# Optimization experiments

Hardware: AMD Instinct MI355X
Metric: run time of the kernel (lower is better)

The kernel has to match this reference:

```python
"""Two-layer hybrid decoder trunk with parallel head-group token mixing.

Each layer runs a macaron SwiGLU FFN pair around one parallel token-mixing sub-layer:
  x = x + 1/2 * SwiGLU_1(RMSNorm(x))
  h = RMSNorm(x); p = h @ W_in   (one combined projection, columns split among head groups)
    group A (8 ch-groups, 512 ch): Conformer conv module: GLU -> causal depthwise conv(31) -> LayerNorm -> swish
    group B (8 heads, 512 ch):     chunked causal spatial gating: u * (tril(W_s) v_chunk + b), chunks of 128
    group C (16 q heads / 4 kv heads, 1024 ch): sliding-window(128) GQA with per-head sinks, partial rotary
  x = x + concat(A, B, C) @ W_out
  x = x + 1/2 * SwiGLU_2(RMSNorm(x))
Final RMSNorm.

Inputs: x (BATCH, SEQ, D_MODEL) float32, positions (BATCH, SEQ) int32, per-layer weights stacked on a
leading DEPTH axis. Output: (BATCH, SEQ, D_MODEL).
"""
import jax, jax.numpy as jnp
from jax import lax

D_MODEL = 2048
BATCH = 4
SEQ = 4096
DEPTH = 2

D_MIX = D_MODEL
HEAD_DIM = 64
N_Q_HEADS = 16
N_KV_HEADS = 4
GQ = N_Q_HEADS // N_KV_HEADS
WINDOW = 128
ATTN_BLOCK = 128
ROT_DIM = HEAD_DIM // 4
ROPE_THETA = 500000.0
CONV_GROUPS = 8
CONV_CH = CONV_GROUPS * HEAD_DIM
CONV_WIDTH = 31
SGU_HEADS = 8
SGU_CH = SGU_HEADS * HEAD_DIM
SGU_CHUNK = 128
D_FF = 5632
FFN_RESIDUAL_WEIGHT = 0.5
NORM_EPS = 1e-5

Q_END = N_Q_HEADS * HEAD_DIM
K_END = Q_END + N_KV_HEADS * HEAD_DIM
V_END = K_END + N_KV_HEADS * HEAD_DIM
CONV_END = V_END + 2 * CONV_CH
IN_COLS = CONV_END + 2 * SGU_CH


def rms_norm(x, g):
    xf = x.astype(jnp.float32)
    y = xf * lax.rsqrt(jnp.mean(xf * xf, axis=-1, keepdims=True) + NORM_EPS)
    return (y * g.astype(jnp.float32)).astype(x.dtype)


def layer_norm(x, g, b):
    xf = x.astype(jnp.float32)
    mu = jnp.mean(xf, axis=-1, keepdims=True)
    xc = xf - mu
    y = xc * lax.rsqrt(jnp.mean(xc * xc, axis=-1, keepdims=True) + NORM_EPS)
    return (y * g.astype(jnp.float32) + b.astype(jnp.float32)).astype(x.dtype)


def swiglu(h, w_in, w_out):
    gu = h @ w_in
    return (jax.nn.silu(gu[..., :D_FF]) * gu[..., D_FF:]) @ w_out


def rope_tables(positions):
    inv_freq = 1.0 / (ROPE_THETA ** (jnp.arange(0, ROT_DIM, 2, dtype=jnp.float32) / ROT_DIM))
    ang = positions.astype(jnp.float32)[..., None] * inv_freq
    return jnp.cos(ang), jnp.sin(ang)


def apply_partial_rope(t, cos, sin):
    half = ROT_DIM // 2
    t1 = t[..., :half].astype(jnp.float32)
    t2 = t[..., half:ROT_DIM].astype(jnp.float32)
    c = cos[:, :, None, :]
    s = sin[:, :, None, :]
    rot = jnp.concatenate([t1 * c - t2 * s, t2 * c + t1 * s], axis=-1).astype(t.dtype)
    return jnp.concatenate([rot, t[..., ROT_DIM:]], axis=-1)


def sliding_window_attention(q, k, v, sinks):
    B, S = q.shape[0], q.shape[1]
    nb = S // ATTN_BLOCK
    qb = q.reshape(B, nb, ATTN_BLOCK, N_KV_HEADS, GQ, HEAD_DIM)

    def with_prev(t):
        tb = t.reshape(B, nb, ATTN_BLOCK, N_KV_HEADS, HEAD_DIM)
        prev = jnp.concatenate([jnp.zeros_like(tb[:, :1]), tb[:, :-1]], axis=1)
        return jnp.concatenate([prev, tb], axis=2)

    kk, vv = with_prev(k), with_prev(v)
    scores = jnp.einsum('bnqhgd,bnkhd->bnhgqk', qb, kk).astype(jnp.float32) * (HEAD_DIM ** -0.5)
    qi = jnp.arange(ATTN_BLOCK)[:, None]
    kj = jnp.arange(2 * ATTN_BLOCK)[None, :]
    dist = qi + ATTN_BLOCK - kj
    band = (dist >= 0) & (dist < WINDOW)
    kpos = jnp.arange(nb)[:, None, None] * ATTN_BLOCK + kj[None] - ATTN_BLOCK
    mask = band[None] & (kpos >= 0)
    scores = jnp.where(mask[None, :, None, None], scores, jnp.float32(-1e30))
    s = sinks.astype(jnp.float32).reshape(N_KV_HEADS, GQ)[None, None, :, :, None, None]
    m = jnp.maximum(jnp.max(scores, axis=-1, keepdims=True), s)
    p = jnp.exp(scores - m)
    p = p / (jnp.sum(p, axis=-1, keepdims=True) + jnp.exp(s - m))
    out = jnp.einsum('bnhgqk,bnkhd->bnqhgd', p.astype(v.dtype), vv)
    return out.reshape(B, S, N_Q_HEADS * HEAD_DIM)


def conv_module(a, dw_w, dw_b, ln_g, ln_b):
    h = a[..., :CONV_CH] * jax.nn.sigmoid(a[..., CONV_CH:])
    hp = jnp.pad(h, ((0, 0), (CONV_WIDTH - 1, 0), (0, 0)))
    y = lax.conv_general_dilated(hp, dw_w[:, None, :].astype(h.dtype), window_strides=(1,),
                                 padding='VALID', dimension_numbers=('NWC', 'WIO', 'NWC'),
                                 feature_group_count=CONV_CH) + dw_b
    return jax.nn.silu(layer_norm(y, ln_g, ln_b))


def spatial_gating(a, ln_g, ln_b, w_s, b_s):
    B, S = a.shape[0], a.shape[1]
    u = a[..., :SGU_CH]
    v = layer_norm(a[..., SGU_CH:], ln_g, ln_b)
    vb = v.reshape(B, S // SGU_CHUNK, SGU_CHUNK, SGU_HEADS, HEAD_DIM)
    causal = jnp.tril(jnp.ones((SGU_CHUNK, SGU_CHUNK), dtype=bool))
    ws = jnp.where(causal[None], w_s, jnp.zeros_like(w_s))
    mixed = jnp.einsum('hts,bnshd->bnthd', ws, vb) + b_s.T[None, None, :, :, None]
    return u * mixed.reshape(B, S, SGU_CH)


def setup_inputs(seed: int = 0) -> dict:
    key = jax.random.key(seed)
    ks = jax.random.split(key, 24)
    L, D, F = DEPTH, D_MODEL, D_FF
    nrm = lambda k, shape, scale: jax.random.normal(k, shape, jnp.float32) * scale
    gain = lambda k, shape: 1.0 + 0.05 * jax.random.normal(k, shape, jnp.float32)
    x = jax.random.normal(ks[0], (BATCH, SEQ, D), jnp.float32)
    offs = jax.random.randint(ks[1], (BATCH, 1), 0, 1024, dtype=jnp.int32)
    positions = (jnp.arange(SEQ, dtype=jnp.int32)[None, :] + offs).astype(jnp.int32)
    return {
        'x': x,
        'positions': positions,
        'norm_ffn1': gain(ks[2], (L, D)),
        'ffn1_w_in': nrm(ks[3], (L, D, 2 * F), D ** -0.5),
        'ffn1_w_out': nrm(ks[4], (L, F, D), F ** -0.5),
        'norm_mix': gain(ks[5], (L, D)),
        'w_in': nrm(ks[6], (L, D, IN_COLS), D ** -0.5),
        'conv_dw_w': nrm(ks[7], (L, CONV_WIDTH, CONV_CH), CONV_WIDTH ** -0.5),
        'conv_dw_b': nrm(ks[8], (L, CONV_CH), 0.02),
        'conv_ln_g': gain(ks[9], (L, CONV_CH)),
        'conv_ln_b': nrm(ks[10], (L, CONV_CH), 0.02),
        'sgu_ln_g': gain(ks[11], (L, SGU_CH)),
        'sgu_ln_b': nrm(ks[12], (L, SGU_CH), 0.02),
        'sgu_w': nrm(ks[13], (L, SGU_HEADS, SGU_CHUNK, SGU_CHUNK), SGU_CHUNK ** -0.5),
        'sgu_b': 1.0 + 0.1 * jax.random.normal(ks[14], (L, SGU_HEADS, SGU_CHUNK), jnp.float32),
        'attn_sinks': nrm(ks[15], (L, N_Q_HEADS), 0.5),
        'w_out': nrm(ks[16], (L, D_MIX, D), D_MIX ** -0.5),
        'norm_ffn2': gain(ks[17], (L, D)),
        'ffn2_w_in': nrm(ks[18], (L, D, 2 * F), D ** -0.5),
        'ffn2_w_out': nrm(ks[19], (L, F, D), F ** -0.5),
        'final_norm': gain(ks[20], (D,)),
    }


def reference(x, positions, norm_ffn1, ffn1_w_in, ffn1_w_out, norm_mix, w_in, conv_dw_w, conv_dw_b,
              conv_ln_g, conv_ln_b, sgu_ln_g, sgu_ln_b, sgu_w, sgu_b, attn_sinks, w_out,
              norm_ffn2, ffn2_w_in, ffn2_w_out, final_norm):
    B, S = x.shape[0], x.shape[1]
    cos, sin = rope_tables(positions)
    for l in range(DEPTH):
        h = rms_norm(x, norm_ffn1[l])
        x = x + FFN_RESIDUAL_WEIGHT * swiglu(h, ffn1_w_in[l], ffn1_w_out[l])
        h = rms_norm(x, norm_mix[l])
        p = h @ w_in[l]
        q = apply_partial_rope(p[..., :Q_END].reshape(B, S, N_Q_HEADS, HEAD_DIM), cos, sin)
        k = apply_partial_rope(p[..., Q_END:K_END].reshape(B, S, N_KV_HEADS, HEAD_DIM), cos, sin)
        v = p[..., K_END:V_END].reshape(B, S, N_KV_HEADS, HEAD_DIM)
        attn = sliding_window_attention(q, k, v, attn_sinks[l])
        conv = conv_module(p[..., V_END:CONV_END], conv_dw_w[l], conv_dw_b[l],
                           conv_ln_g[l], conv_ln_b[l])
        sgu = spatial_gating(p[..., CONV_END:], sgu_ln_g[l], sgu_ln_b[l],
                             sgu_w[l], sgu_b[l])
        x = x + jnp.concatenate([attn, conv, sgu], axis=-1) @ w_out[l]
        h = rms_norm(x, norm_ffn2[l])
        x = x + FFN_RESIDUAL_WEIGHT * swiglu(h, ffn2_w_in[l], ffn2_w_out[l])
    return rms_norm(x, final_norm)
```

## Files before the change

kernel.hip:

```cpp
#include <hip/hip_runtime.h>
#include <hip/hip_cooperative_groups.h>
#include <cstdio>
#include <cstdint>
namespace cg = cooperative_groups;
namespace pg8 {
#define PG8_LAS __attribute__((address_space(3)))
typedef unsigned short bf16_t;
typedef short bf16x8 __attribute__((ext_vector_type(8)));
typedef float f32x4 __attribute__((ext_vector_type(4)));
typedef unsigned u32x4 __attribute__((ext_vector_type(4)));
constexpr int BM = 256, BK = 64, HALF = 128, HTB = HALF * BK * 2  , STAGE_BYTES = 8 * HTB, NXCD = 8, WGM = 8;

__host__ __device__ __forceinline__ int lds_byte(int r, int c) { const int st = (r >> 4) * 2 + (c >> 5), rr = r & 15, cc = c & 31, ob = rr * 64 + cc * 2; return st * 1024 + (ob ^ (((ob >> 9) & 1) << 5)); }
__host__ __device__ __forceinline__ void stage_rc(int b, int& R, int& C) { const int st = b / 1024, sb = b % 1024, swz = sb ^ (((sb >> 9) & 1) << 5); R = (st >> 1) * 16 + swz / 64; C = (st & 1) * 32 + (swz % 64) / 2; }
__host__ __device__ __forceinline__ int perm32(int rho) { const int n = rho >> 4, i = rho & 15; return 8 * (i >> 2) + 4 * n + (i & 3); }

struct Unit { int pm, pn; };
struct Gemm { const bf16_t* A; const bf16_t* Bt; int M, N, K; };

struct StaticOrder {
    int nM, nN, nwg, G, c;
    __host__ __device__ void init(int M, int N, int G_, int c_) { nM = M / BM; nN = N / BM; nwg = nM * nN; G = G_; c = c_; }
    __host__ __device__ bool next(int i, Unit& u) const {
        const long L = (long)i * G + c; if (L >= nwg) return false;
        int wgid = (int)L; { const int q = nwg / NXCD, r = nwg % NXCD, xcd = wgid % NXCD, off = wgid / NXCD; wgid = (xcd < r ? xcd * (q + 1) : r * (q + 1) + (xcd - r) * q) + off; }
        const int nig = WGM * nN, gid = wgid / nig, fm = gid * WGM, gsz = (nM - fm) < WGM ? (nM - fm) : WGM;
        u.pm = fm + ((wgid % nig) % gsz); u.pn = (wgid % nig) / gsz; return true;
    }
    __device__ __forceinline__ void a_ready(const Unit&) const {}
    __device__ __forceinline__ void done(const Unit&) const {}
};

__device__ __forceinline__ unsigned cvt_pk_bf16(float lo, float hi) { unsigned r; asm volatile("v_cvt_pk_bf16_f32 %0, %1, %2" : "=v"(r) : "v"(lo), "v"(hi)); return r; }
typedef float f32x2 __attribute__((ext_vector_type(2)));
template <class Epi, class Sched, bool ALIGN_EPI = false, bool SP2 = false>
__device__ __forceinline__ void gemm_phase(PG8_LAS unsigned char* lds, const Gemm g, const Sched& S, const Epi& E) {
    int tid_ = threadIdx.x; asm volatile("" : "+v"(tid_));
    const int tid = tid_, wid = __builtin_amdgcn_readfirstlane(tid >> 6), lane = tid & 63, wr = wid >> 2, wc = wid & 3, fr = lane & 15, fq = lane >> 4;
    const int K = g.K, nt = K / BK;
    unsigned voffA[2], voffB[2];
#pragma unroll
    for (int i = 0; i < 2; ++i) { int R, C; stage_rc(tid * 16 + i * 8192, R, C); const int Rb = Epi::PERM ? ((R & ~31) + perm32(R & 31)) : R;
        voffA[i] = (unsigned)(R * K + C) * 2u; voffB[i] = (unsigned)(Rb * K + C) * 2u; }
    const size_t kstep = (size_t)(BK * 2);
    const size_t hstep = (size_t)HALF * K * 2;
    const size_t tstep = 2 * hstep;
    const unsigned ldsw = (unsigned)wid * 1024u;
    const int aoff = lds_byte(wr * 64 + fr, fq * 8), boff = lds_byte(wc * 32 + fr, fq * 8);
#define PG8_SA(b, h) (((b) * 2 + (h)) * HTB)
#define PG8_SB(b, h) ((4 + (b) * 2 + (h)) * HTB)
#define PG8_STAGE(bufoff, gbase, voff) do { _Pragma("unroll") for (int _i = 0; _i < 2; ++_i) \
        __builtin_amdgcn_global_load_lds((const unsigned*)((const char*)(gbase) + (voff)[_i]), (PG8_LAS unsigned*)(lds + (bufoff) + ldsw + _i * 8192), 16, 0, 0); } while (0)
#define PG8_LDA(dst, b, h) do { _Pragma("unroll") for (int m = 0; m < 4; ++m) _Pragma("unroll") for (int k = 0; k < 2; ++k) dst[m][k] = *(const PG8_LAS bf16x8*)(lds + PG8_SA(b, h) + aoff + m * 2048 + k * 1024); } while (0)
#define PG8_LDB(dst, b, h) do { _Pragma("unroll") for (int n = 0; n < 2; ++n) _Pragma("unroll") for (int k = 0; k < 2; ++k) dst[n][k] = *(const PG8_LAS bf16x8*)(lds + PG8_SB(b, h) + boff + n * 2048 + k * 1024); } while (0)
#define PG8_MMA(ai, bj, At, Bt) do { __builtin_amdgcn_s_setprio(1); _Pragma("unroll") for (int m = 0; m < 4; ++m) _Pragma("unroll") for (int n = 0; n < 2; ++n) _Pragma("unroll") for (int k = 0; k < 2; ++k) \
        acc[ai][bj][m][n] = __builtin_amdgcn_mfma_f32_16x16x32_bf16(Bt[n][k], At[m][k], acc[ai][bj][m][n], 0, 0, 0); __builtin_amdgcn_s_setprio(0); } while (0)
#define PG8_WAIT_V(n) asm volatile("s_waitcnt vmcnt(" #n ")" ::: "memory")
#define PG8_WAIT_L(n) asm volatile("s_waitcnt lgkmcnt(" #n ")" ::: "memory")
#define PG8_BAR __builtin_amdgcn_s_barrier()
#define PG8_SCHED __builtin_amdgcn_sched_barrier(0)
    Unit cur, nxt; int ui = 0;
    if (!S.next(0, cur)) return;
    f32x4 acc[2][2][4][2];
#pragma unroll
    for (int a = 0; a < 2; ++a)
#pragma unroll
        for (int b = 0; b < 2; ++b)
#pragma unroll
            for (int m = 0; m < 4; ++m)
#pragma unroll
                for (int n = 0; n < 2; ++n) acc[a][b][m][n] = (f32x4){0.f, 0.f, 0.f, 0.f};
    bf16x8 At[4][2], B0[2][2], B1[2][2];
    const char* cA = (const char*)g.A + (size_t)cur.pm * tstep; const char* cB = (const char*)g.Bt + (size_t)cur.pn * tstep;
    S.a_ready(cur);
    if constexpr (SP2) {
        PG8_STAGE(PG8_SB(0, 0), cB, voffB); PG8_STAGE(PG8_SB(0, 1), cB + hstep, voffB); PG8_STAGE(PG8_SA(0, 0), cA, voffA); PG8_STAGE(PG8_SA(0, 1), cA + hstep, voffA);
        if (wr == 1) PG8_BAR;
        PG8_WAIT_V(2); PG8_BAR;
        PG8_STAGE(PG8_SB(1, 0), cB + kstep, voffB); PG8_STAGE(PG8_SA(1, 0), cA + kstep, voffA); PG8_STAGE(PG8_SB(1, 1), cB + hstep + kstep, voffB);
        PG8_WAIT_V(6); PG8_BAR;
    } else {
        PG8_STAGE(PG8_SB(0, 0), cB, voffB); PG8_STAGE(PG8_SA(0, 0), cA, voffA); PG8_STAGE(PG8_SB(0, 1), cB + hstep, voffB); PG8_STAGE(PG8_SA(0, 1), cA + hstep, voffA);
        if (wr == 1) PG8_BAR;
        PG8_WAIT_V(4); PG8_BAR;
        PG8_STAGE(PG8_SB(1, 0), cB + kstep, voffB); PG8_STAGE(PG8_SA(1, 0), cA + kstep, voffA); PG8_STAGE(PG8_SB(1, 1), cB + hstep + kstep, voffB);
        PG8_WAIT_V(6); PG8_BAR;
    }
    for (;;) {
        const bool has_next = S.next(ui + 1, nxt);
        const char* nA = has_next ? (const char*)g.A + (size_t)nxt.pm * tstep : cA; const char* nB = has_next ? (const char*)g.Bt + (size_t)nxt.pn * tstep : cB;
        for (int t = 0; t < nt; t += 2) {
            const bool last = (t == nt - 2);
            const char* a1 = cA + (size_t)(t + 1) * kstep;
            const char* a2 = last ? nA : cA + (size_t)(t + 2) * kstep; const char* b2 = last ? nB : cB + (size_t)(t + 2) * kstep;
            const char* a3 = a2 + kstep; const char* b3 = b2 + kstep;
            if (last && has_next) S.a_ready(nxt);
            if constexpr (SP2) {
            PG8_LDB(B0, 0, 0); PG8_LDB(B1, 0, 1); PG8_SCHED; PG8_LDA(At, 0, 0); PG8_STAGE(PG8_SA(1, 1), a1 + hstep, voffA);
            PG8_WAIT_V(8); PG8_WAIT_L(0); PG8_BAR; PG8_MMA(0, 0, At, B0); PG8_MMA(0, 1, At, B1); PG8_BAR; PG8_SCHED;
            PG8_LDA(At, 0, 1); PG8_STAGE(PG8_SB(0, 0), b2, voffB); PG8_STAGE(PG8_SB(0, 1), b2 + hstep, voffB); PG8_STAGE(PG8_SA(0, 0), a2, voffA);
            PG8_WAIT_V(8); PG8_WAIT_L(0); PG8_BAR; PG8_MMA(1, 0, At, B0); PG8_MMA(1, 1, At, B1); PG8_BAR; PG8_SCHED;
            PG8_LDB(B0, 1, 0); PG8_LDB(B1, 1, 1); PG8_SCHED; PG8_LDA(At, 1, 0); PG8_STAGE(PG8_SA(0, 1), a2 + hstep, voffA);
            PG8_WAIT_V(8); PG8_WAIT_L(0); PG8_BAR; PG8_MMA(0, 0, At, B0); PG8_MMA(0, 1, At, B1); PG8_BAR; PG8_SCHED;
            PG8_LDA(At, 1, 1); PG8_STAGE(PG8_SB(1, 0), b3, voffB); PG8_STAGE(PG8_SB(1, 1), b3 + hstep, voffB); PG8_STAGE(PG8_SA(1, 0), a3, voffA);
            PG8_WAIT_V(8); PG8_WAIT_L(0); PG8_BAR; PG8_MMA(1, 0, At, B0); PG8_MMA(1, 1, At, B1); PG8_BAR; PG8_SCHED;
            } else {
            PG8_LDB(B0, 0, 0); PG8_SCHED; PG8_LDA(At, 0, 0); PG8_STAGE(PG8_SA(1, 1), a1 + hstep, voffA);
            PG8_WAIT_L(8); PG8_BAR; PG8_WAIT_L(0); PG8_MMA(0, 0, At, B0); PG8_BAR; PG8_SCHED;
            PG8_LDB(B1, 0, 1); PG8_STAGE(PG8_SB(0, 0), b2, voffB);
            PG8_BAR; PG8_WAIT_L(0); PG8_MMA(0, 1, At, B1); PG8_BAR;
            PG8_LDA(At, 0, 1); PG8_STAGE(PG8_SA(0, 0), a2, voffA);
            PG8_BAR; PG8_WAIT_L(0); PG8_MMA(1, 0, At, B0); PG8_BAR; PG8_SCHED;
            PG8_STAGE(PG8_SB(0, 1), b2 + hstep, voffB);
            PG8_WAIT_V(6); PG8_BAR; PG8_MMA(1, 1, At, B1); PG8_BAR;
            PG8_LDB(B0, 1, 0); PG8_SCHED; PG8_LDA(At, 1, 0); PG8_STAGE(PG8_SA(0, 1), a2 + hstep, voffA);
            PG8_WAIT_L(8); PG8_BAR; PG8_WAIT_L(0); PG8_MMA(0, 0, At, B0); PG8_BAR; PG8_SCHED;
            PG8_LDB(B1, 1, 1); PG8_STAGE(PG8_SB(1, 0), b3, voffB);
            PG8_BAR; PG8_WAIT_L(0); PG8_MMA(0, 1, At, B1); PG8_BAR;
            PG8_LDA(At, 1, 1); PG8_STAGE(PG8_SA(1, 0), a3, voffA);
            PG8_BAR; PG8_WAIT_L(0); PG8_MMA(1, 0, At, B0); PG8_BAR; PG8_SCHED;
            PG8_STAGE(PG8_SB(1, 1), b3 + hstep, voffB);
            PG8_WAIT_V(6); PG8_BAR; PG8_MMA(1, 1, At, B1); PG8_BAR;
            }
        }
        if constexpr (ALIGN_EPI) { if (wr == 0) PG8_BAR; }
        if constexpr (!Epi::AFTER_DRAIN) { E(acc, cur, wr, wc, fr, fq); S.done(cur); }
        if (!has_next) break;
#pragma unroll
        for (int a = 0; a < 2; ++a)
#pragma unroll
            for (int b = 0; b < 2; ++b)
#pragma unroll
                for (int m = 0; m < 4; ++m)
#pragma unroll
                    for (int n = 0; n < 2; ++n) acc[a][b][m][n] = (f32x4){0.f, 0.f, 0.f, 0.f};
        cur = nxt; cA = nA; cB = nB; ++ui;
        if constexpr (ALIGN_EPI) { if (wr == 1) PG8_BAR; }
    }
    PG8_WAIT_V(0);
    if constexpr (!ALIGN_EPI) { if (wr == 0) PG8_BAR; }
    PG8_BAR;
    if constexpr (Epi::AFTER_DRAIN) { E.fused(acc, cur, wr, wc, fr, fq, lds, wid, lane); S.done(cur); }
#undef PG8_SA
#undef PG8_SB
#undef PG8_STAGE
#undef PG8_LDA
#undef PG8_LDB
#undef PG8_MMA
#undef PG8_WAIT_V
#undef PG8_WAIT_L
#undef PG8_BAR
#undef PG8_SCHED
}
}

#define LAS __attribute__((address_space(3)))
typedef unsigned short bf16;
typedef unsigned v4u __attribute__((ext_vector_type(4)));
typedef unsigned v2u __attribute__((ext_vector_type(2)));
typedef float f32x4 __attribute__((ext_vector_type(4)));
typedef short bf16x8 __attribute__((ext_vector_type(8)));
typedef LAS unsigned char* ldsp;

constexpr int M = 16384, D = 2048, FF = 5632, NFF = 2 * FF, NIN = 3584, PW = 3072, SEQ = 4096;
constexpr float EPS = 1e-5f, LOG2E = 1.4426950408889634f;
constexpr int NTHREADS = 512, NWAVES = 8;
constexpr int LDS_BYTES = 147456;

constexpr size_t MiB = 1u << 20;
constexpr size_t WS_SS = 1 * MiB;
constexpr size_t WS_CS = 2 * MiB;
constexpr size_t WS_W = 4 * MiB;
constexpr size_t WL_F1I = 0, WL_F1O = 44 * MiB, WL_IN = 66 * MiB, WL_OUT = 80 * MiB, WL_F2I = 88 * MiB, WL_F2O = 132 * MiB, WL_SIZE = 154 * MiB;
constexpr size_t WS_XB = WS_W + 2 * WL_SIZE;
constexpr size_t WS_ACT = WS_XB + 64 * MiB;
constexpr size_t WS_P = WS_ACT, WS_MX = WS_ACT + 96 * MiB;
constexpr size_t WS_END = WS_ACT + 176 * MiB;

__device__ __forceinline__ float bflo(unsigned u) { return __uint_as_float(u << 16); }
__device__ __forceinline__ float bfhi(unsigned u) { return __uint_as_float(u & 0xffff0000u); }
__device__ __forceinline__ unsigned pk(float lo, float hi) { return pg8::cvt_pk_bf16(lo, hi); }
__device__ __forceinline__ float wave_sum(float v) {
    v += __builtin_bit_cast(float, __builtin_amdgcn_update_dpp(0, __builtin_bit_cast(int, v), 0x111, 0xf, 0xf, true));
    v += __builtin_bit_cast(float, __builtin_amdgcn_update_dpp(0, __builtin_bit_cast(int, v), 0x112, 0xf, 0xf, true));
    v += __builtin_bit_cast(float, __builtin_amdgcn_update_dpp(0, __builtin_bit_cast(int, v), 0x114, 0xf, 0xf, true));
    v += __builtin_bit_cast(float, __builtin_amdgcn_update_dpp(0, __builtin_bit_cast(int, v), 0x118, 0xf, 0xf, true));
    v += __builtin_bit_cast(float, __builtin_amdgcn_update_dpp(0, __builtin_bit_cast(int, v), 0x142, 0xa, 0xf, false));
    v += __builtin_bit_cast(float, __builtin_amdgcn_update_dpp(0, __builtin_bit_cast(int, v), 0x143, 0xc, 0xf, false));
    return __builtin_bit_cast(float, __builtin_amdgcn_readlane(__builtin_bit_cast(int, v), 63));
}
__device__ __forceinline__ float fast_sigmoid(float x) { return __builtin_amdgcn_rcpf(1.0f + __builtin_amdgcn_exp2f(-x * LOG2E)); }

struct EpiSwiGLU {
    static constexpr bool PERM = true, AFTER_DRAIN = false;
    bf16* O; const float* ss;
    __device__ __forceinline__ void operator()(const f32x4 (&acc)[2][2][4][2], const pg8::Unit& u, int wr, int wc, int fr, int fq) const {
        const int row0 = u.pm * 256 + wr * 64 + fr, col0 = u.pn * 128 + wc * 32 + 8 * fq;
#pragma unroll
        for (int ai = 0; ai < 2; ++ai)
#pragma unroll
            for (int m = 0; m < 4; ++m) {
                const int row = row0 + ai * 128 + m * 16;
                const float r = rsqrtf(ss[row] * (1.0f / D) + EPS);
                float o[8];
#pragma unroll
                for (int n = 0; n < 2; ++n)
#pragma unroll
                    for (int i = 0; i < 4; ++i) { const float g = acc[ai][0][m][n][i] * r, uu = acc[ai][1][m][n][i] * r; o[4 * n + i] = g * fast_sigmoid(g) * uu; }
                v4u w; w.x = pk(o[0], o[1]); w.y = pk(o[2], o[3]); w.z = pk(o[4], o[5]); w.w = pk(o[6], o[7]);
                *(v4u*)(O + (size_t)row * FF + col0) = w;
                if (m & 1) asm volatile("" ::: "memory");
            }
    }
};
struct EpiResid {
    static constexpr bool PERM = true, AFTER_DRAIN = false;
    const float* base; float* out; bf16* xb; float* ss_out; float scale;
    __device__ __forceinline__ void operator()(const f32x4 (&acc)[2][2][4][2], const pg8::Unit& u, int wr, int wc, int fr, int fq) const {
        const int row0 = u.pm * 256 + wr * 64 + fr, col0 = u.pn * 256 + wc * 32 + 8 * fq;
#pragma unroll
        for (int ai = 0; ai < 2; ++ai)
#pragma unroll
            for (int m = 0; m < 4; ++m) {
                const int row = row0 + ai * 128 + m * 16; float sq = 0.f;
#pragma unroll
                for (int bj = 0; bj < 2; ++bj) {
                    const size_t off = (size_t)row * D + col0 + bj * 128;
                    const f32x4 b0 = *(const f32x4*)(base + off), b1 = *(const f32x4*)(base + off + 4);
                    const f32x4 x0 = b0 + acc[ai][bj][m][0] * scale, x1 = b1 + acc[ai][bj][m][1] * scale;
                    *(f32x4*)(out + off) = x0; *(f32x4*)(out + off + 4) = x1;
                    v4u w; w.x = pk(x0[0], x0[1]); w.y = pk(x0[2], x0[3]); w.z = pk(x1[0], x1[1]); w.w = pk(x1[2], x1[3]);
                    *(v4u*)(xb + off) = w;
                    sq += (x0[0] * x0[0] + x0[1] * x0[1]) + (x0[2] * x0[2] + x0[3] * x0[3]) + (x1[0] * x1[0] + x1[1] * x1[1]) + (x1[2] * x1[2] + x1[3] * x1[3]);
                }
                sq += __shfl_xor(sq, 16); sq += __shfl_xor(sq, 32);
                if (fq == 0) unsafeAtomicAdd(ss_out + row, sq);
                asm volatile("" ::: "memory");
            }
    }
};
struct EpiMixIn {
    static constexpr bool PERM = true, AFTER_DRAIN = false;
    bf16* P; const float* ss; const float* cs;
    __device__ __forceinline__ void operator()(const f32x4 (&acc)[2][2][4][2], const pg8::Unit& u, int wr, int wc, int fr, int fq) const {
        const int row0 = u.pm * 256 + wr * 64 + fr, pn = u.pn, lc = wc * 32 + 8 * fq;
#pragma unroll
        for (int ai = 0; ai < 2; ++ai)
#pragma unroll
            for (int m = 0; m < 4; ++m) {
                const int row = row0 + ai * 128 + m * 16;
                const float r = rsqrtf(ss[row] * (1.0f / D) + EPS);
                f32x4 a0 = acc[ai][0][m][0] * r, a1 = acc[ai][0][m][1] * r, b0 = acc[ai][1][m][0] * r, b1 = acc[ai][1][m][1] * r;
                bf16* prow = P + (size_t)row * PW;
                if (pn >= 6 && pn < 10) {
                    float o[8];
#pragma unroll
                    for (int i = 0; i < 4; ++i) { o[i] = a0[i] * fast_sigmoid(b0[i]); o[4 + i] = a1[i] * fast_sigmoid(b1[i]); }
                    v4u w; w.x = pk(o[0], o[1]); w.y = pk(o[2], o[3]); w.z = pk(o[4], o[5]); w.w = pk(o[6], o[7]);
                    *(v4u*)(prow + 1536 + 128 * (pn - 6) + lc) = w;
                } else {
                    if (pn < 5) {
                        if ((wc & 1) == 0) {
                            f32x4 pa0, pa1, pb0, pb1;
#pragma unroll
                            for (int i = 0; i < 4; ++i) { pa0[i] = __shfl_xor(a0[i], 16); pa1[i] = __shfl_xor(a1[i], 16); pb0[i] = __shfl_xor(b0[i], 16); pb1[i] = __shfl_xor(b1[i], 16); }
                            if (fq < 2) {
                                const float* c = cs + (size_t)row * 16;
                                const f32x4 c0 = *(const f32x4*)c, c1 = *(const f32x4*)(c + 4); f32x4 s0 = *(const f32x4*)(c + 8), s1 = *(const f32x4*)(c + 12);
                                if (fq == 0) { s0 = -s0; s1 = -s1; }
                                a0 = a0 * c0 + pa0 * s0; a1 = a1 * c1 + pa1 * s1; b0 = b0 * c0 + pb0 * s0; b1 = b1 * c1 + pb1 * s1;
                            }
                        }
                        if (pn < 4) { a0 = a0 * 0.125f; a1 = a1 * 0.125f; b0 = b0 * 0.125f; b1 = b1 * 0.125f; }
                    }
                    const int cb = (pn <= 5 ? 256 * pn : 256 * pn - 512) + lc;
                    v4u w; w.x = pk(a0[0], a0[1]); w.y = pk(a0[2], a0[3]); w.z = pk(a1[0], a1[1]); w.w = pk(a1[2], a1[3]);
                    *(v4u*)(prow + cb) = w;
                    v4u z; z.x = pk(b0[0], b0[1]); z.y = pk(b0[2], b0[3]); z.z = pk(b1[0], b1[1]); z.w = pk(b1[2], b1[3]);
                    *(v4u*)(prow + cb + 128) = z;
                }
                asm volatile("" ::: "memory");
            }
    }
};

__device__ __forceinline__ void transpose_item(const float* W, int K, int N, const float* g, bf16* WT, int k0, int n0, int sn0, LAS float* scr, int lane) {
#pragma unroll
    for (int i = 0; i < 32; ++i) { const int kk = 2 * i + (lane >> 5); float w = W[(size_t)(k0 + kk) * N + sn0 + (lane & 31)]; if (g) w *= g[k0 + kk]; scr[kk * 33 + (lane & 31)] = w; }
    asm volatile("s_waitcnt lgkmcnt(0)" ::: "memory");
    const int c = lane & 7;
#pragma unroll
    for (int j = 0; j < 4; ++j) { const int n = (lane >> 3) + 8 * j; const LAS float* s = scr + (8 * c) * 33 + n;
        v4u o; o.x = pk(s[0 * 33], s[1 * 33]); o.y = pk(s[2 * 33], s[3 * 33]); o.z = pk(s[4 * 33], s[5 * 33]); o.w = pk(s[6 * 33], s[7 * 33]);
        *(v4u*)(WT + (size_t)(n0 + n) * K + k0 + 8 * c) = o; }
    asm volatile("s_waitcnt lgkmcnt(0)" ::: "memory");
}
__device__ __forceinline__ int src_col(int mode, int n0) {
    if (mode == 1) return ((n0 >> 7) & 1) * FF + 128 * (n0 >> 8) + (n0 & 127);
    if (mode == 2) { const int pn = n0 >> 8; if (pn >= 6 && pn < 10) return 1536 + 512 * ((n0 >> 7) & 1) + 128 * (pn - 6) + (n0 & 127); }
    return n0;
}
__device__ __forceinline__ void convert_matrix(const float* W, int K, int N, const float* g, bf16* WT, int mode, int item, LAS float* scr, int lane) {
    const int nblk = N / 32, kb = item / nblk, nb = item % nblk;
    transpose_item(W, K, N, g, WT, 64 * kb, 32 * nb, src_col(mode, 32 * nb), scr, lane);
}

struct Args {
    const float* x; const int* pos;
    const float *norm_ffn1, *ffn1_w_in, *ffn1_w_out, *norm_mix, *w_in, *conv_dw_w, *conv_dw_b, *conv_ln_g, *conv_ln_b, *sgu_ln_g, *sgu_ln_b, *sgu_w, *sgu_b, *attn_sinks, *w_out,
        *norm_ffn2, *ffn2_w_in, *ffn2_w_out, *final_norm;
    float* out; unsigned char* ws;
};

__device__ __forceinline__ void prologue(const Args& a, ldsp lds, int gw, int NGW, int lane, int wave) {
    LAS float* scr = (LAS float*)(lds + wave * 16384);
    constexpr int I_FI = (D / 64) * (NFF / 32), I_FO = (FF / 64) * (D / 32), I_IN = (D / 64) * (NIN / 32), I_OUT = (D / 64) * (D / 32);
    constexpr int I_LAYER = 2 * I_FI + 2 * I_FO + I_IN + I_OUT;
    for (int it = gw; it < 2 * I_LAYER; it += NGW) {
        const int l = it / I_LAYER; int r = it % I_LAYER;
        unsigned char* wl = a.ws + WS_W + (size_t)l * WL_SIZE;
        if (r < I_FI) { convert_matrix(a.ffn1_w_in + (size_t)l * D * NFF, D, NFF, a.norm_ffn1 + l * D, (bf16*)(wl + WL_F1I), 1, r, scr, lane); continue; } r -= I_FI;
        if (r < I_FI) { convert_matrix(a.ffn2_w_in + (size_t)l * D * NFF, D, NFF, a.norm_ffn2 + l * D, (bf16*)(wl + WL_F2I), 1, r, scr, lane); continue; } r -= I_FI;
        if (r < I_IN) { convert_matrix(a.w_in + (size_t)l * D * NIN, D, NIN, a.norm_mix + l * D, (bf16*)(wl + WL_IN), 2, r, scr, lane); continue; } r -= I_IN;
        if (r < I_FO) { convert_matrix(a.ffn1_w_out + (size_t)l * FF * D, FF, D, nullptr, (bf16*)(wl + WL_F1O), 0, r, scr, lane); continue; } r -= I_FO;
        if (r < I_FO) { convert_matrix(a.ffn2_w_out + (size_t)l * FF * D, FF, D, nullptr, (bf16*)(wl + WL_F2O), 0, r, scr, lane); continue; } r -= I_FO;
        convert_matrix(a.w_out + (size_t)l * D * D, D, D, nullptr, (bf16*)(wl + WL_OUT), 0, r, scr, lane);
    }
}

__device__ __forceinline__ void prologue_rows(const Args& a, int gw, int NGW, int lane, int gtid, int NGT) {
    bf16* XB = (bf16*)(a.ws + WS_XB); float* ss0 = (float*)(a.ws + WS_SS);
    for (int m = gw; m < M; m += NGW) {
        const f32x4* xr = (const f32x4*)(a.x + (size_t)m * D) + lane; v2u* o8 = (v2u*)(XB + (size_t)m * D) + lane; float s = 0.f;
#pragma unroll
        for (int j = 0; j < 8; ++j) { const f32x4 v = xr[64 * j]; s += (v[0] * v[0] + v[1] * v[1]) + (v[2] * v[2] + v[3] * v[3]); v2u w; w.x = pk(v[0], v[1]); w.y = pk(v[2], v[3]); o8[64 * j] = w; }
        s = wave_sum(s);
        if (lane == 0) ss0[m] = s;
    }
    for (int i = gtid; i < 6 * M; i += NGT) ss0[M + i] = 0.f;
    float* cs = (float*)(a.ws + WS_CS);
    for (int i = gtid; i < M * 8; i += NGT) {
        const int m = i >> 3, f = i & 7;
        const float invf[8] = {1.0f, 0.193922758102417f, 0.03760603070259094f, 0.00729266507551074f, 0.001414213445968926f, 0.00027424818836152554f, 5.318296462064609e-05f, 1.0313385246263351e-05f};
        float fr_ = invf[0];
#pragma unroll
        for (int k = 1; k < 8; ++k) fr_ = (f == k) ? invf[k] : fr_;
        const float ang = (float)a.pos[m] * fr_;
        double t = (double)ang * 0.15915494309189533577; t -= __builtin_rint(t);
        const float tf = (float)t;
        cs[(size_t)m * 16 + f] = __builtin_amdgcn_cosf(tf); cs[(size_t)m * 16 + 8 + f] = __builtin_amdgcn_sinf(tf);
    }
}

#define MFMA16(a, b, c) __builtin_amdgcn_mfma_f32_16x16x32_bf16(a, b, c, 0, 0, 0)

__device__ __forceinline__ void attn_unit(ldsp lds, const bf16* P, bf16* MX, const float* sinks, int b, int n, int g, int tid) {
    const int lane = tid & 63, wid = tid >> 6, fr = lane & 15, fq = lane >> 4;
    ldsp Kl = lds; ldsp Vl = lds + 36864;
    const int tok0 = b * SEQ + n * 128;
    const int hq = 4 * g + (wid >> 1), half = wid & 1;
    v4u kvr[4], vvr[4];
#pragma unroll
    for (int i = 0; i < 4; ++i) {
        const int p = tid + 512 * i, key = p >> 3, ch = p & 7;
        kvr[i] = (v4u){0u, 0u, 0u, 0u}; vvr[i] = (v4u){0u, 0u, 0u, 0u};
        if (n > 0 || key >= 128) { const bf16* src = P + (size_t)(tok0 - 128 + key) * PW + 64 * g + 8 * ch; kvr[i] = *(const v4u*)(src + 1024); vvr[i] = *(const v4u*)(src + 1280); }
    }
    const bf16* qbase = P + (size_t)(tok0 + 64 * half + fr) * PW + 64 * hq + 8 * fq;
    bf16x8 qn0 = *(const bf16x8*)qbase, qn1 = *(const bf16x8*)(qbase + 32);
    const float sink = sinks[hq];
#pragma unroll
    for (int i = 0; i < 4; ++i) {
        const int p = tid + 512 * i, key = p >> 3, ch = p & 7;
        *(LAS v4u*)(Kl + key * 144 + ch * 16) = kvr[i];
#pragma unroll
        for (int j = 0; j < 8; ++j) { const unsigned e = (vvr[i][j >> 1] >> (16 * (j & 1))) & 0xffffu; *(LAS unsigned short*)(Vl + (8 * ch + j) * 528 + key * 2) = (unsigned short)e; }
    }
    __syncthreads();
#pragma unroll 1
    for (int mt = 0; mt < 4; ++mt) {
        const int mp = 4 * half + mt;
        const bf16x8 q0 = qn0, q1 = qn1;
        { const bf16* qnx = qbase + (size_t)(16 * (mt < 3 ? mt + 1 : 3)) * PW; qn0 = *(const bf16x8*)qnx; qn1 = *(const bf16x8*)(qnx + 32); }
        f32x4 s[9];
#pragma unroll
        for (int kt = 0; kt < 9; ++kt) {
            ldsp kp = Kl + (16 * (mp + kt) + fr) * 144 + fq * 16;
            const bf16x8 k0 = *(const LAS bf16x8*)kp, k1 = *(const LAS bf16x8*)(kp + 64);
            f32x4 z = {0.f, 0.f, 0.f, 0.f};
            z = MFMA16(k0, q0, z); z = MFMA16(k1, q1, z); s[kt] = z;
        }
#pragma unroll
        for (int i = 0; i < 4; ++i) { if (!(4 * fq + i > fr)) s[0][i] = -1e30f; if (!(4 * fq + i <= fr)) s[8][i] = -1e30f; }
        if (n == 0) {
#pragma unroll
            for (int kt = 0; kt < 8; ++kt) if (mp + kt < 8) s[kt] = (f32x4){-1e30f, -1e30f, -1e30f, -1e30f};
        }
        float mx = sink;
#pragma unroll
        for (int kt = 0; kt < 9; ++kt) mx = fmaxf(mx, fmaxf(fmaxf(s[kt][0], s[kt][1]), fmaxf(s[kt][2], s[kt][3])));
        mx = fmaxf(mx, __shfl_xor(mx, 16)); mx = fmaxf(mx, __shfl_xor(mx, 32));
        float sum = 0.f; const float mxl = mx * LOG2E;
#pragma unroll
        for (int kt = 0; kt < 9; ++kt)
#pragma unroll
            for (int i = 0; i < 4; ++i) { const float p = __builtin_amdgcn_exp2f(s[kt][i] * LOG2E - mxl); s[kt][i] = p; sum += p; }
        sum += __shfl_xor(sum, 16); sum += __shfl_xor(sum, 32);
        sum += __builtin_amdgcn_exp2f(sink * LOG2E - mxl);
        const float inv = 1.0f / sum;
        f32x4 o[4];
#pragma unroll
        for (int nd = 0; nd < 4; ++nd) o[nd] = (f32x4){0.f, 0.f, 0.f, 0.f};
#pragma unroll
        for (int sp = 0; sp < 5; ++sp) {
            const int tA = mp + 2 * sp, tB = (sp < 4) ? tA + 1 : tA;
            v4u pw; pw.x = pk(s[2 * sp][0], s[2 * sp][1]); pw.y = pk(s[2 * sp][2], s[2 * sp][3]);
            const int iB = (sp < 4) ? 2 * sp + 1 : 8;
            if (sp < 4) { pw.z = pk(s[iB][0], s[iB][1]); pw.w = pk(s[iB][2], s[iB][3]); } else { pw.z = 0u; pw.w = 0u; }
            const bf16x8 pf = __builtin_bit_cast(bf16x8, pw);
#pragma unroll
            for (int nd = 0; nd < 4; ++nd) {
                ldsp vr = Vl + (16 * nd + fr) * 528 + 8 * fq;
                v4u vw; const v2u va = *(const LAS v2u*)(vr + 32 * tA), vb = *(const LAS v2u*)(vr + 32 * tB);
                vw.x = va.x; vw.y = va.y; vw.z = vb.x; vw.w = vb.y;
                o[nd] = MFMA16(__builtin_bit_cast(bf16x8, vw), pf, o[nd]);
            }
        }
        bf16* orow = MX + (size_t)(tok0 + 16 * mp + fr) * D + 64 * hq + 4 * fq;
#pragma unroll
        for (int nd = 0; nd < 4; ++nd) { v2u w; w.x = pk(o[nd][0] * inv, o[nd][1] * inv); w.y = pk(o[nd][2] * inv, o[nd][3] * inv); *(v2u*)(orow + 16 * nd) = w; }
    }
    __syncthreads();
}

typedef float f32x2 __attribute__((ext_vector_type(2)));
__device__ __forceinline__ void conv_unit(ldsp lds, const bf16* P, bf16* MX, const float* dw_w, const float* dw_b, const float* ln_g, const float* ln_b, int cu, int tid) {
    const int lane = tid & 63, wid = tid >> 6;
    const int tok0 = 32 * cu, s0 = tok0 & (SEQ - 1);
    ldsp Wl = lds + 65536;
    v4u st[8]; f32x4 sw[8];
#pragma unroll
    for (int i = 0; i < 8; ++i) {
        const int p = tid + NTHREADS * i, r = p >> 6, c = p & 63; st[i] = (v4u){0u, 0u, 0u, 0u};
        if (p < 3968 && s0 - 30 + r >= 0) st[i] = *(const v4u*)(P + (size_t)(tok0 - 30 + r) * PW + 1536 + 8 * c);
        sw[i] = (f32x4){0.f, 0.f, 0.f, 0.f};
        if (p < 3968) sw[i] = *(const f32x4*)(dw_w + 4 * p);
    }
#pragma unroll
    for (int i = 0; i < 8; ++i) {
        const int p = tid + NTHREADS * i, r = p >> 6, c = p & 63;
        if (p < 3968) { *(LAS v4u*)(lds + r * 1040 + c * 16) = st[i]; *(LAS f32x4*)(Wl + p * 16) = sw[i]; }
    }
    __syncthreads();
    const int c0 = 8 * lane;
    f32x2 acc[4][4];
#pragma unroll
    for (int t = 0; t < 4; ++t)
#pragma unroll
        for (int k = 0; k < 4; ++k) acc[t][k] = (f32x2){0.f, 0.f};
    ldsp rb = lds + (4 * wid) * 1040 + lane * 16; ldsp wb = Wl + lane * 32;
#pragma unroll 1
    for (int j = 0; j < 31; ++j) {
        const f32x4 w0 = *(const LAS f32x4*)(wb + j * 2048), w1 = *(const LAS f32x4*)(wb + j * 2048 + 16);
        const f32x2 wv[4] = {{w0[0], w0[1]}, {w0[2], w0[3]}, {w1[0], w1[1]}, {w1[2], w1[3]}};
#pragma unroll
        for (int t = 0; t < 4; ++t) {
            const v4u hv = *(const LAS v4u*)(rb + (t + j) * 1040);
#pragma unroll
            for (int k = 0; k < 4; ++k) { const f32x2 h2 = {bflo(hv[k]), bfhi(hv[k])}; acc[t][k] += h2 * wv[k]; }
        }
    }
    const f32x4 bb0 = *(const f32x4*)(dw_b + c0), bb1 = *(const f32x4*)(dw_b + c0 + 4), g0 = *(const f32x4*)(ln_g + c0), g1 = *(const f32x4*)(ln_g + c0 + 4), e0 = *(const f32x4*)(ln_b + c0), e1 = *(const f32x4*)(ln_b + c0 + 4);
#pragma unroll
    for (int t = 0; t < 4; ++t) {
        f32x4 y0 = (f32x4){acc[t][0][0], acc[t][0][1], acc[t][1][0], acc[t][1][1]} + bb0, y1 = (f32x4){acc[t][2][0], acc[t][2][1], acc[t][3][0], acc[t][3][1]} + bb1;
        const float s = (y0[0] + y0[1]) + (y0[2] + y0[3]) + (y1[0] + y1[1]) + (y1[2] + y1[3]);
        const float mean = wave_sum(s) * (1.0f / 512.0f);
        y0 = y0 - mean; y1 = y1 - mean;
        const float q = (y0[0] * y0[0] + y0[1] * y0[1]) + (y0[2] * y0[2] + y0[3] * y0[3]) + (y1[0] * y1[0] + y1[1] * y1[1]) + (y1[2] * y1[2] + y1[3] * y1[3]);
        const float rstd = __builtin_amdgcn_rsqf(wave_sum(q) * (1.0f / 512.0f) + EPS);
        y0 = y0 * rstd * g0 + e0; y1 = y1 * rstd * g1 + e1;
#pragma unroll
        for (int c = 0; c < 4; ++c) { y0[c] = y0[c] * fast_sigmoid(y0[c]); y1[c] = y1[c] * fast_sigmoid(y1[c]); }
        v4u w; w.x = pk(y0[0], y0[1]); w.y = pk(y0[2], y0[3]); w.z = pk(y1[0], y1[1]); w.w = pk(y1[2], y1[3]);
        *(v4u*)(MX + (size_t)(tok0 + 4 * wid + t) * D + 1024 + c0) = w;
    }
    __syncthreads();
}

__device__ __forceinline__ void sgu_unit(ldsp lds, const bf16* P, bf16* MX, const float* ln_g, const float* ln_b, const float* w_s, const float* b_s, int ck, int hf, int tid) {
    const int lane = tid & 63, wid = tid >> 6, fr = lane & 15, fq = lane >> 4;
    const int tok0 = 128 * ck, c0 = 8 * lane;
    const int hl = wid >> 1, hh = 4 * hf + hl, th = wid & 1;
    {
        const f32x4 g0 = *(const f32x4*)(ln_g + c0), g1 = *(const f32x4*)(ln_g + c0 + 4), e0 = *(const f32x4*)(ln_b + c0), e1 = *(const f32x4*)(ln_b + c0 + 4);
#pragma unroll 1
        for (int i4 = 0; i4 < 16; i4 += 4) {
        v4u raw4[4];
#pragma unroll
        for (int i = 0; i < 4; ++i) raw4[i] = *(const v4u*)(P + (size_t)(tok0 + 16 * wid + i4 + i) * PW + 2560 + c0);
#pragma unroll
        for (int i = 0; i < 4; ++i) {
            const int sidx = 16 * wid + i4 + i; const v4u rw = raw4[i];
            float v[8] = {bflo(rw.x), bfhi(rw.x), bflo(rw.y), bfhi(rw.y), bflo(rw.z), bfhi(rw.z), bflo(rw.w), bfhi(rw.w)};
            float s = 0.f;
#pragma unroll
            for (int c = 0; c < 8; ++c) s += v[c];
            const float mean = wave_sum(s) * (1.0f / 512.0f); float q = 0.f;
#pragma unroll
            for (int c = 0; c < 8; ++c) { v[c] -= mean; q += v[c] * v[c]; }
            const float rstd = __builtin_amdgcn_rsqf(wave_sum(q) * (1.0f / 512.0f) + EPS);
            if ((lane >> 5) == hf) {
#pragma unroll
                for (int c = 0; c < 8; ++c) { const float vn = v[c] * rstd * (c < 4 ? g0[c & 3] : g1[c & 3]) + (c < 4 ? e0[c & 3] : e1[c & 3]);
                    *(LAS unsigned short*)(lds + ((c0 & 255) + c) * 272 + 2 * sidx) = (unsigned short)(pk(vn, 0.f) & 0xffffu); }
            }
        }
        }
    }
    __syncthreads();
#pragma unroll 1
    for (int m = 0; m < 4; ++m) {
        const int t0 = 64 * th + 16 * m, t = t0 + fr;
        f32x4 acc[4];
#pragma unroll
        for (int nd = 0; nd < 4; ++nd) acc[nd] = (f32x4){0.f, 0.f, 0.f, 0.f};
        const float* wrow = w_s + ((size_t)hh * 128 + t) * 128;
        const int nks = (t0 + 15) / 32 + 1;
        f32x4 wa[4], wb[4];
#pragma unroll
        for (int ks = 0; ks < 4; ++ks) { const int kk = ks < nks ? ks : 0; wa[ks] = *(const f32x4*)(wrow + 32 * kk + 8 * fq); wb[ks] = *(const f32x4*)(wrow + 32 * kk + 8 * fq + 4); }
        const float bias = b_s[hh * 128 + t];
        v2u uu[4];
#pragma unroll
        for (int nd = 0; nd < 4; ++nd) uu[nd] = *(const v2u*)(P + (size_t)(tok0 + t) * PW + 2048 + 64 * hh + 16 * nd + 4 * fq);
#pragma unroll
        for (int ks = 0; ks < 4; ++ks) {
            if (ks < nks) {
                const int sb = 32 * ks + 8 * fq;
                f32x4 xa = wa[ks], xb = wb[ks];
#pragma unroll
                for (int i = 0; i < 4; ++i) { xa[i] = (sb + i <= t) ? xa[i] : 0.f; xb[i] = (sb + 4 + i <= t) ? xb[i] : 0.f; }
                v4u ww; ww.x = pk(xa[0], xa[1]); ww.y = pk(xa[2], xa[3]); ww.z = pk(xb[0], xb[1]); ww.w = pk(xb[2], xb[3]);
                const bf16x8 wf = __builtin_bit_cast(bf16x8, ww);
#pragma unroll
                for (int nd = 0; nd < 4; ++nd) {
                    const bf16x8 vf = *(const LAS bf16x8*)(lds + (64 * hl + 16 * nd + fr) * 272 + 64 * ks + 16 * fq);
                    acc[nd] = MFMA16(vf, wf, acc[nd]);
                }
            }
        }
#pragma unroll
        for (int nd = 0; nd < 4; ++nd) {
            const int ch = 64 * hh + 16 * nd + 4 * fq;
            v2u w; w.x = pk((acc[nd][0] + bias) * bflo(uu[nd].x), (acc[nd][1] + bias) * bfhi(uu[nd].x)); w.y = pk((acc[nd][2] + bias) * bflo(uu[nd].y), (acc[nd][3] + bias) * bfhi(uu[nd].y));
            *(v2u*)(MX + (size_t)(tok0 + t) * D + 1536 + ch) = w;
        }
    }
    __syncthreads();
}

#define XB_TMO      128
#define XB_XCNT(j)  (256  + 64 * (j))
#define XB_XSUB(j)  (1280 + 64 * (j))
#define XB_XGEN(j)  (2304 + 64 * (j))
#define XB_TOP      3328
#define XB_TOPGEN   3392
#define XCD_BAR_WORDS 3456
#define XB_SPIN_CAP (1u << 23)

__device__ __forceinline__ unsigned xb_ld(unsigned* p)              { return __hip_atomic_load(p, __ATOMIC_RELAXED, __HIP_MEMORY_SCOPE_AGENT); }
__device__ __forceinline__ unsigned xb_add(unsigned* p, unsigned v) { return __hip_atomic_fetch_add(p, v, __ATOMIC_RELAXED, __HIP_MEMORY_SCOPE_AGENT); }
__device__ __forceinline__ unsigned xb_xcc_id() { return (unsigned)__builtin_amdgcn_s_getreg((3 << 11) | 20) & 0xFu; }
#define XB_SPIN(cond, bar) do { unsigned _sp = 0; while (cond) { __builtin_amdgcn_s_sleep(1); \
    if ((++_sp & 255u) == 0u) { if (xb_ld(&(bar)[XB_TMO])) break; if (_sp > XB_SPIN_CAP) { atomicAdd(&(bar)[XB_TMO], 1u); break; } } } } while (0)

struct XcdBarrier {
    unsigned* bar; unsigned x;
    volatile LAS unsigned* st;
};

__device__ __forceinline__ XcdBarrier xcd_barrier_post(unsigned* bar, volatile LAS unsigned* st) {
    XcdBarrier b; b.bar = bar; b.x = xb_xcc_id(); b.st = st;
    if (threadIdx.x == 0) (void)xb_add(&bar[XB_XCNT(b.x)], 1u);
    return b;
}
__device__ __forceinline__ void xcd_barrier_complete(unsigned* bar, unsigned x, unsigned& nloc, unsigned& nx) {
    const unsigned G = gridDim.x * gridDim.y * gridDim.z;
    unsigned sum, cnt, mine, sp = 0u;
    for (;;) {
        sum = 0u; cnt = 0u; mine = 0u;
#pragma unroll
        for (unsigned j = 0; j < 16; ++j) { const unsigned c = xb_ld(&bar[XB_XCNT(j)]); sum += c; cnt += (c > 0u) ? 1u : 0u; mine = (j == x) ? c : mine; }
        if (sum == G) break;
        __builtin_amdgcn_s_sleep(1);
        if ((++sp & 255u) == 0u) { if (xb_ld(&bar[XB_TMO])) break; if (sp > XB_SPIN_CAP) { atomicAdd(&bar[XB_TMO], 1u); break; } }
    }
    nloc = mine > 0u ? mine : 1u; nx = cnt > 0u ? cnt : 1u;
}

__device__ __forceinline__ void xcd_barrier(const XcdBarrier& b) {
    asm volatile("s_waitcnt vmcnt(0)" ::: "memory");
    __syncthreads();
    if (threadIdx.x == 0) {
        unsigned* bar = b.bar;
        __builtin_amdgcn_s_waitcnt(0);
        unsigned nloc = b.st[0], nx = b.st[1];
        if (nloc == 0u) { xcd_barrier_complete(bar, b.x, nloc, nx); b.st[0] = nloc; b.st[1] = nx; }
        const unsigned old = xb_add(&bar[XB_XSUB(b.x)], 1u);
        const unsigned gen = old / nloc;
        if (old + 1u == (gen + 1u) * nloc) {
            __builtin_amdgcn_fence(__ATOMIC_RELEASE, "agent");
            asm volatile("s_waitcnt vmcnt(0)" ::: "memory");
            const unsigned og = xb_add(&bar[XB_TOP], 1u);
            const unsigned tg = og / nx;
            if (og + 1u == (tg + 1u) * nx) xb_add(&bar[XB_TOPGEN], 1u);
            else XB_SPIN(xb_ld(&bar[XB_TOPGEN]) == tg, bar);
            __builtin_amdgcn_fence(__ATOMIC_ACQUIRE, "agent");
            xb_add(&bar[XB_XGEN(b.x)], 1u);
// ... 111 lines not shown
```

Before: 5.504 ms.

## Widen weight-transpose tiles with vectorized loads and hoist rsqrt out of epilogues

The prologue weight conversion now processes 64x128 tiles per wave. Each lane issues 16-byte vector global loads, packs pairs of rows to bf16 before writing to LDS, and then emits 16 vector stores. This is meant to cut the cost of the fp32->bf16 transpose that runs every call. Separately, the SwiGLU and MixIn epilogues preload all eight row sums of squares and compute the rsqrt up front with the hardware rsq builtin, and the compiler memory barriers are relaxed to every other row. The larger tiles increase LDS use per wave (16640 bytes) and register pressure, and the changed barrier placement may affect store scheduling.

```diff
diff --git a/kernel.hip b/kernel.hip
--- a/kernel.hip
+++ b/kernel.hip
@@ -196,12 +196,17 @@
     bf16* O; const float* ss;
     __device__ __forceinline__ void operator()(const f32x4 (&acc)[2][2][4][2], const pg8::Unit& u, int wr, int wc, int fr, int fq) const {
         const int row0 = u.pm * 256 + wr * 64 + fr, col0 = u.pn * 128 + wc * 32 + 8 * fq;
+        float rr[8];
+#pragma unroll
+        for (int k = 0; k < 8; ++k) rr[k] = ss[row0 + (k >> 2) * 128 + (k & 3) * 16];
+#pragma unroll
+        for (int k = 0; k < 8; ++k) rr[k] = __builtin_amdgcn_rsqf(rr[k] * (1.0f / D) + EPS);
 #pragma unroll
         for (int ai = 0; ai < 2; ++ai)
 #pragma unroll
             for (int m = 0; m < 4; ++m) {
                 const int row = row0 + ai * 128 + m * 16;
-                const float r = rsqrtf(ss[row] * (1.0f / D) + EPS);
+                const float r = rr[ai * 4 + m];
                 float o[8];
 #pragma unroll
                 for (int n = 0; n < 2; ++n)
@@ -209,7 +214,6 @@
                     for (int i = 0; i < 4; ++i) { const float g = acc[ai][0][m][n][i] * r, uu = acc[ai][1][m][n][i] * r; o[4 * n + i] = g * fast_sigmoid(g) * uu; }
                 v4u w; w.x = pk(o[0], o[1]); w.y = pk(o[2], o[3]); w.z = pk(o[4], o[5]); w.w = pk(o[6], o[7]);
                 *(v4u*)(O + (size_t)row * FF + col0) = w;
-                if (m & 1) asm volatile("" ::: "memory");
             }
     }
 };
@@ -235,7 +239,7 @@
                 }
                 sq += __shfl_xor(sq, 16); sq += __shfl_xor(sq, 32);
                 if (fq == 0) unsafeAtomicAdd(ss_out + row, sq);
-                asm volatile("" ::: "memory");
+                if (m & 1) asm volatile("" ::: "memory");
             }
     }
 };
@@ -244,12 +248,17 @@
     bf16* P; const float* ss; const float* cs;
     __device__ __forceinline__ void operator()(const f32x4 (&acc)[2][2][4][2], const pg8::Unit& u, int wr, int wc, int fr, int fq) const {
         const int row0 = u.pm * 256 + wr * 64 + fr, pn = u.pn, lc = wc * 32 + 8 * fq;
+        float rr[8];
+#pragma unroll
+        for (int k = 0; k < 8; ++k) rr[k] = ss[row0 + (k >> 2) * 128 + (k & 3) * 16];
+#pragma unroll
+        for (int k = 0; k < 8; ++k) rr[k] = __builtin_amdgcn_rsqf(rr[k] * (1.0f / D) + EPS);
 #pragma unroll
         for (int ai = 0; ai < 2; ++ai)
 #pragma unroll
             for (int m = 0; m < 4; ++m) {
                 const int row = row0 + ai * 128 + m * 16;
-                const float r = rsqrtf(ss[row] * (1.0f / D) + EPS);
+                const float r = rr[ai * 4 + m];
                 f32x4 a0 = acc[ai][0][m][0] * r, a1 = acc[ai][0][m][1] * r, b0 = acc[ai][1][m][0] * r, b1 = acc[ai][1][m][1] * r;
                 bf16* prow = P + (size_t)row * PW;
                 if (pn >= 6 && pn < 10) {
@@ -279,20 +288,33 @@
                     v4u z; z.x = pk(b0[0], b0[1]); z.y = pk(b0[2], b0[3]); z.z = pk(b1[0], b1[1]); z.w = pk(b1[2], b1[3]);
                     *(v4u*)(prow + cb + 128) = z;
                 }
-                asm volatile("" ::: "memory");
+                if (m & 1) asm volatile("" ::: "memory");
             }
     }
 };
 
-__device__ __forceinline__ void transpose_item(const float* W, int K, int N, const float* g, bf16* WT, int k0, int n0, int sn0, LAS float* scr, int lane) {
-#pragma unroll
-    for (int i = 0; i < 32; ++i) { const int kk = 2 * i + (lane >> 5); float w = W[(size_t)(k0 + kk) * N + sn0 + (lane & 31)]; if (g) w *= g[k0 + kk]; scr[kk * 33 + (lane & 31)] = w; }
+__device__ __forceinline__ void transpose_item(const float* W, int K, int N, const float* g, bf16* WT, int k0, int n0, int sn0, LAS unsigned* scr, int lane) {
+    const int c4 = lane & 31, ph = lane >> 5;
+    const float* src = W + (size_t)(k0 + 2 * ph) * N + sn0 + 4 * c4;
+    f32x4 ra[16], rb[16];
+#pragma unroll
+    for (int i = 0; i < 16; ++i) { ra[i] = *(const f32x4*)(src + (size_t)(4 * i) * N); rb[i] = *(const f32x4*)(src + (size_t)(4 * i + 1) * N); }
+#pragma unroll
+    for (int i = 0; i < 16; ++i) {
+        const int p = ph + 2 * i;
+        float ga = 1.f, gb = 1.f; if (g) { ga = g[k0 + 2 * p]; gb = g[k0 + 2 * p + 1]; }
+        LAS unsigned* d = scr + p * 129 + c4;
+        d[0] = pk(ra[i][0] * ga, rb[i][0] * gb); d[32] = pk(ra[i][1] * ga, rb[i][1] * gb); d[64] = pk(ra[i][2] * ga, rb[i][2] * gb); d[96] = pk(ra[i][3] * ga, rb[i][3] * gb);
+    }
     asm volatile("s_waitcnt lgkmcnt(0)" ::: "memory");
-    const int c = lane & 7;
-#pragma unroll
-    for (int j = 0; j < 4; ++j) { const int n = (lane >> 3) + 8 * j; const LAS float* s = scr + (8 * c) * 33 + n;
-        v4u o; o.x = pk(s[0 * 33], s[1 * 33]); o.y = pk(s[2 * 33], s[3 * 33]); o.z = pk(s[4 * 33], s[5 * 33]); o.w = pk(s[6 * 33], s[7 * 33]);
-        *(v4u*)(WT + (size_t)(n0 + n) * K + k0 + 8 * c) = o; }
+    const int c = lane & 7, q = lane >> 3;
+#pragma unroll
+    for (int j = 0; j < 16; ++j) {
+        const int n = 4 * ((q & 3) + 4 * (j >> 1)) + ((q >> 2) + 2 * (j & 1));
+        const LAS unsigned* sp = scr + (4 * c) * 129 + (n & 3) * 32 + (n >> 2);
+        v4u o; o.x = sp[0]; o.y = sp[129]; o.z = sp[258]; o.w = sp[387];
+        *(v4u*)(WT + (size_t)(n0 + n) * K + k0 + 8 * c) = o;
+    }
     asm volatile("s_waitcnt lgkmcnt(0)" ::: "memory");
 }
 __device__ __forceinline__ int src_col(int mode, int n0) {
@@ -300,9 +322,9 @@
     if (mode == 2) { const int pn = n0 >> 8; if (pn >= 6 && pn < 10) return 1536 + 512 * ((n0 >> 7) & 1) + 128 * (pn - 6) + (n0 & 127); }
     return n0;
 }
-__device__ __forceinline__ void convert_matrix(const float* W, int K, int N, const float* g, bf16* WT, int mode, int item, LAS float* scr, int lane) {
-    const int nblk = N / 32, kb = item / nblk, nb = item % nblk;
-    transpose_item(W, K, N, g, WT, 64 * kb, 32 * nb, src_col(mode, 32 * nb), scr, lane);
+__device__ __forceinline__ void convert_matrix(const float* W, int K, int N, const float* g, bf16* WT, int mode, int item, LAS unsigned* scr, int lane) {
+    const int nblk = N / 128, kb = item / nblk, nb = item % nblk;
+    transpose_item(W, K, N, g, WT, 64 * kb, 128 * nb, src_col(mode, 128 * nb), scr, lane);
 }
 
 struct Args {
@@ -313,8 +335,8 @@
 };
 
 __device__ __forceinline__ void prologue(const Args& a, ldsp lds, int gw, int NGW, int lane, int wave) {
-    LAS float* scr = (LAS float*)(lds + wave * 16384);
-    constexpr int I_FI = (D / 64) * (NFF / 32), I_FO = (FF / 64) * (D / 32), I_IN = (D / 64) * (NIN / 32), I_OUT = (D / 64) * (D / 32);
+    LAS unsigned* scr = (LAS unsigned*)(lds + wave * 16640);
+    constexpr int I_FI = (D / 64) * (NFF / 128), I_FO = (FF / 64) * (D / 128), I_IN = (D / 64) * (NIN / 128), I_OUT = (D / 64) * (D / 128);
     constexpr int I_LAYER = 2 * I_FI + 2 * I_FO + I_IN + I_OUT;
     for (int it = gw; it < 2 * I_LAYER; it += NGW) {
         const int l = it / I_LAYER; int r = it % I_LAYER;
```

New measurement: 5.220 ms. 1.05x faster.
